# Performance work log

Hardware: AMD Instinct MI355X
Metric: run time of the kernel (lower is better)

## Reference

```python
"""Four post-norm (DeepNorm) layers of a chunk-causal hybrid streaming encoder trunk.

Each layer: x -> LN(alpha*x + W_o[ sig(g_a)*up_a(HGRN2(x)) + sig(g_b)*up_b(S5(x)) ])
            x -> LN(alpha*x + PEER(x))
Input  x: (BATCH, SEQ, D_MODEL) float32.
Output  : (BATCH, SEQ, D_MODEL).
"""
import math
import jax, jax.numpy as jnp
from jax import lax
import numpy as np

D_MODEL = 2048
BATCH = 1
SEQ = 8192
DEPTH = 4

CHUNK = 64
A_HEADS = 8
A_KDIM = 128
A_VDIM = 128
A_KWIDTH = A_HEADS * A_KDIM
A_VWIDTH = A_HEADS * A_VDIM
B_GROUPS = 64
B_GROUP_CH = 16
B_STATE = 64
B_WIDTH = B_GROUPS * B_GROUP_CH
S5_DT_MIN = 1e-3
S5_DT_MAX = 1e-1
S5_EIG_CLIP = -1e-4
IN_SIZES = (A_KWIDTH, A_KWIDTH, A_VWIDTH, A_VWIDTH, B_WIDTH, D_MODEL, D_MODEL)
IN_COLS = sum(IN_SIZES)
IN_SPLITS = tuple(int(v) for v in np.cumsum(IN_SIZES)[:-1])
P_HEADS = 8
P_QDIM = 256
P_HALF = P_QDIM // 2
P_NKEYS = 128
P_NEXP = P_NKEYS * P_NKEYS
P_TOPK = 16
P_BLOCK = 128
ALPHA = (2.0 * DEPTH) ** 0.25
BETA = (8.0 * DEPTH) ** -0.25
LN_EPS = 1e-5
RMS_EPS = 1e-6


def layer_norm(x, g, b):
    xf = x.astype(jnp.float32)
    mu = jnp.mean(xf, axis=-1, keepdims=True)
    var = jnp.mean(jnp.square(xf - mu), axis=-1, keepdims=True)
    y = (xf - mu) * lax.rsqrt(var + LN_EPS) * g.astype(jnp.float32) + b.astype(jnp.float32)
    return y.astype(x.dtype)


def hgrn2_lower_bounds(lb_logits):
    p = jax.nn.softmax(lb_logits.astype(jnp.float32), axis=0)
    c = jnp.cumsum(p, axis=0)
    return c - c[0:1]


def hgrn2_mixer(q, fz, i, g, lb, norm_g):
    bsz, L, _ = q.shape
    nc = L // CHUNK
    f32 = jnp.float32
    q = q.astype(f32); fz = fz.astype(f32); i = i.astype(f32)
    logf = jnp.logaddexp(jnp.log(lb), jnp.log1p(-lb) + jax.nn.log_sigmoid(fz))
    k = -jnp.expm1(logf)

    def to_chunks(t, d):
        return jnp.moveaxis(t.reshape(bsz, nc, CHUNK, A_HEADS, d), 1, 0)

    qc = to_chunks(q, A_KDIM)
    kc = to_chunks(k, A_KDIM)
    vc = to_chunks(i, A_VDIM)
    bc = jnp.cumsum(to_chunks(logf, A_KDIM), axis=2)
    mask = jnp.tril(jnp.ones((CHUNK, CHUNK), dtype=bool))[None, :, :, None, None]

    def step(S, inp):
        qq, kk, vv, bb = inp
        b_last = bb[:, -1]
        o_inter = jnp.einsum('bthd,bhdv->bthv', qq * jnp.exp(bb), S)
        diff = bb[:, :, None] - bb[:, None, :]
        decay = jnp.exp(jnp.where(mask, diff, -jnp.inf))
        att = jnp.sum(qq[:, :, None] * kk[:, None, :] * decay, axis=-1)
        o_intra = jnp.einsum('btsh,bshv->bthv', att, vv)
        k_tail = kk * jnp.exp(b_last[:, None] - bb)
        S = jnp.exp(b_last)[..., None] * S + jnp.einsum('bshd,bshv->bhdv', k_tail, vv)
        return S, o_inter + o_intra

    S0 = jnp.zeros((bsz, A_HEADS, A_KDIM, A_VDIM), f32)
    _, o = lax.scan(step, S0, (qc, kc, vc, bc))
    o = jnp.moveaxis(o, 0, 1).reshape(bsz, L, A_HEADS, A_VDIM)
    o = o * lax.rsqrt(jnp.mean(jnp.square(o), axis=-1, keepdims=True) + RMS_EPS)
    o = o * norm_g.astype(f32).reshape(A_HEADS, A_VDIM)
    o = o.reshape(bsz, L, A_VWIDTH) * jax.nn.sigmoid(g.astype(f32))
    return o


def _complex_affine_combine(e1, e2):
    a1r, a1i, b1r, b1i = e1
    a2r, a2i, b2r, b2i = e2
    ar = a2r * a1r - a2i * a1i
    ai = a2r * a1i + a2i * a1r
    br = a2r * b1r - a2i * b1i + b2r
    bi = a2r * b1i + a2i * b1r + b2i
    return ar, ai, br, bi


def s5_mixer(u, lam_re, lam_im, log_step, b_re, b_im, c_re, c_im, d, w_glu):
    bsz, L, _ = u.shape
    f32 = jnp.float32
    uf = u.astype(f32).reshape(bsz, L, B_GROUPS, B_GROUP_CH)
    lr = jnp.minimum(lam_re.astype(f32), S5_EIG_CLIP)
    li = lam_im.astype(f32)
    dt = jnp.exp(log_step.astype(f32))[:, None]
    mag = jnp.exp(lr * dt)
    ar = mag * jnp.cos(li * dt)
    ai = mag * jnp.sin(li * dt)
    den = lr * lr + li * li
    nr = ar - 1.0
    zr = (nr * lr + ai * li) / den
    zi = (ai * lr - nr * li) / den
    br_, bi_ = b_re.astype(f32), b_im.astype(f32)
    bbr = zr[..., None] * br_ - zi[..., None] * bi_
    bbi = zr[..., None] * bi_ + zi[..., None] * br_
    bur = jnp.einsum('blgn,gpn->blgp', uf, bbr)
    bui = jnp.einsum('blgn,gpn->blgp', uf, bbi)
    a_r = jnp.broadcast_to(ar, bur.shape)
    a_i = jnp.broadcast_to(ai, bui.shape)
    _, _, xr, xi = lax.associative_scan(_complex_affine_combine, (a_r, a_i, bur, bui), axis=1)
    y = (jnp.einsum('blgp,gnp->blgn', xr, c_re.astype(f32))
         - jnp.einsum('blgp,gnp->blgn', xi, c_im.astype(f32))
         + d.astype(f32) * uf)
    y = jax.nn.gelu(y).reshape(bsz, L, B_WIDTH)
    h = y @ w_glu.astype(f32)
    return h[..., :B_WIDTH] * jax.nn.sigmoid(h[..., B_WIDTH:])


def peer_ffn(x, w_q, keys, u_tab, v_tab):
    bsz, L, _ = x.shape
    f32 = jnp.float32
    q = (x @ w_q).astype(f32).reshape(bsz, L, P_HEADS, P_QDIM)
    kf = keys.astype(f32)
    s1 = jnp.einsum('blhd,hnd->blhn', q[..., :P_HALF], kf[:, 0])
    s2 = jnp.einsum('blhd,hnd->blhn', q[..., P_HALF:], kf[:, 1])
    v1, i1 = lax.top_k(s1, P_TOPK)
    v2, i2 = lax.top_k(s2, P_TOPK)
    cand = (v1[..., :, None] + v2[..., None, :]).reshape(bsz, L, P_HEADS, P_TOPK * P_TOPK)
    cid = (i1[..., :, None] * P_NKEYS + i2[..., None, :]).reshape(bsz, L, P_HEADS, P_TOPK * P_TOPK)
    vals, pos = lax.top_k(cand, P_TOPK)
    eid = jnp.take_along_axis(cid, pos, axis=-1)
    gate = jax.nn.softmax(vals, axis=-1).astype(x.dtype)
    nb = L // P_BLOCK

    def blocks(t):
        return jnp.moveaxis(t.reshape((bsz, nb, P_BLOCK) + t.shape[2:]), 1, 0)

    def block_fn(args):
        xb, eb, gb = args
        ue = jnp.take(u_tab, eb, axis=0)
        ve = jnp.take(v_tab, eb, axis=0)
        act = jax.nn.gelu(jnp.einsum('btd,bthkd->bthk', xb, ue)) * gb
        return jnp.einsum('bthk,bthkd->btd', act, ve).astype(x.dtype)

    y = lax.map(block_fn, (blocks(x), blocks(eid), blocks(gate)))
    return jnp.moveaxis(y, 0, 1).reshape(bsz, L, D_MODEL)


def setup_inputs(seed: int = 0) -> dict:
    key = jax.random.key(seed)
    ks = jax.random.split(key, 24)
    f32 = jnp.float32
    nrm = lambda k, s, sc: jax.random.normal(k, s, f32) * sc
    n_idx = jnp.arange(B_STATE, dtype=f32) * math.pi
    return {
        'x': nrm(ks[0], (BATCH, SEQ, D_MODEL), 1.0),
        'w_in': nrm(ks[1], (DEPTH, D_MODEL, IN_COLS), D_MODEL ** -0.5),
        'hgrn_lb_logits': nrm(ks[2], (DEPTH, A_KWIDTH), 0.1),
        'hgrn_norm_g': 1.0 + nrm(ks[3], (DEPTH, A_VWIDTH), 0.02),
        's5_lambda_re': -0.5 + nrm(ks[4], (DEPTH, B_GROUPS, B_STATE), 0.01),
        's5_lambda_im': n_idx + nrm(ks[5], (DEPTH, B_GROUPS, B_STATE), 0.01),
        's5_log_step': jax.random.uniform(ks[6], (DEPTH, B_GROUPS), f32, math.log(S5_DT_MIN), math.log(S5_DT_MAX)),
        's5_b_re': nrm(ks[7], (DEPTH, B_GROUPS, B_STATE, B_GROUP_CH), (2.0 * B_GROUP_CH) ** -0.5),
        's5_b_im': nrm(ks[8], (DEPTH, B_GROUPS, B_STATE, B_GROUP_CH), (2.0 * B_GROUP_CH) ** -0.5),
        's5_c_re': nrm(ks[9], (DEPTH, B_GROUPS, B_GROUP_CH, B_STATE), (2.0 * B_STATE) ** -0.5),
        's5_c_im': nrm(ks[10], (DEPTH, B_GROUPS, B_GROUP_CH, B_STATE), (2.0 * B_STATE) ** -0.5),
        's5_d': nrm(ks[11], (DEPTH, B_GROUPS, B_GROUP_CH), 1.0),
        's5_w_glu': nrm(ks[12], (DEPTH, B_WIDTH, 2 * B_WIDTH), B_WIDTH ** -0.5),
        'w_up_a': nrm(ks[13], (DEPTH, A_VWIDTH, D_MODEL), BETA * A_VWIDTH ** -0.5),
        'w_up_b': nrm(ks[14], (DEPTH, B_WIDTH, D_MODEL), BETA * B_WIDTH ** -0.5),
        'w_o': nrm(ks[15], (DEPTH, D_MODEL, D_MODEL), BETA * D_MODEL ** -0.5),
        'ln1_g': 1.0 + nrm(ks[16], (DEPTH, D_MODEL), 0.02),
        'ln1_b': nrm(ks[17], (DEPTH, D_MODEL), 0.02),
        'peer_w_q': nrm(ks[18], (DEPTH, D_MODEL, P_HEADS * P_QDIM), D_MODEL ** -0.5),
        'peer_keys': nrm(ks[19], (DEPTH, P_HEADS, 2, P_NKEYS, P_HALF), P_HALF ** -0.5),
        'peer_u': nrm(ks[20], (DEPTH, P_NEXP, D_MODEL), D_MODEL ** -0.5),
        'peer_v': nrm(ks[21], (DEPTH, P_NEXP, D_MODEL), BETA * D_MODEL ** -0.5),
        'ln2_g': 1.0 + nrm(ks[22], (DEPTH, D_MODEL), 0.02),
        'ln2_b': nrm(ks[23], (DEPTH, D_MODEL), 0.02),
    }


def reference(x, w_in, hgrn_lb_logits, hgrn_norm_g, s5_lambda_re, s5_lambda_im, s5_log_step,
              s5_b_re, s5_b_im, s5_c_re, s5_c_im, s5_d, s5_w_glu, w_up_a, w_up_b, w_o,
              ln1_g, ln1_b, peer_w_q, peer_keys, peer_u, peer_v, ln2_g, ln2_b):
    lbs = hgrn2_lower_bounds(hgrn_lb_logits)
    for l in range(DEPTH):
        proj = x @ w_in[l]
        qa, fa, ia, ga, ub, gate_a, gate_b = jnp.split(proj, IN_SPLITS, axis=-1)
        oa = hgrn2_mixer(qa, fa, ia, ga, lbs[l], hgrn_norm_g[l]).astype(x.dtype)
        ob = s5_mixer(ub, s5_lambda_re[l], s5_lambda_im[l], s5_log_step[l], s5_b_re[l], s5_b_im[l],
                      s5_c_re[l], s5_c_im[l], s5_d[l], s5_w_glu[l]).astype(x.dtype)
        merged = (jax.nn.sigmoid(gate_a) * (oa @ w_up_a[l])
                  + jax.nn.sigmoid(gate_b) * (ob @ w_up_b[l]))
        x = layer_norm(ALPHA * x + merged @ w_o[l], ln1_g[l], ln1_b[l])
        y = peer_ffn(x, peer_w_q[l], peer_keys[l], peer_u[l], peer_v[l])
        x = layer_norm(ALPHA * x + y, ln2_g[l], ln2_b[l])
    return x
```

## Files before the change

### kernel.hip

```cpp
#include <hip/hip_runtime.h>
#include <cstdio>
#include <cstdint>

#define LAS __attribute__((address_space(3)))
#define GAS __attribute__((address_space(1)))
typedef unsigned short bf16;
typedef unsigned v4u __attribute__((ext_vector_type(4)));
typedef unsigned v2u __attribute__((ext_vector_type(2)));
typedef float f32x4 __attribute__((ext_vector_type(4)));
typedef float f32x2 __attribute__((ext_vector_type(2)));
typedef short bf16x8 __attribute__((ext_vector_type(8)));
typedef short s16x4 __attribute__((ext_vector_type(4)));

#ifndef ONE_LAUNCH
#define ONE_LAUNCH 1
#endif

constexpr int T = 8192, D = 2048, DEPTH = 4, NIN = 9216;
constexpr int AW = 1024;
constexpr int NCH = 128;
constexpr float ALPHA = 1.6817928305074290f;
constexpr float LN_EPS = 1e-5f, RMS_EPS = 1e-6f;
constexpr int NEXP = 16384;
constexpr int LP = 160;
// ... 18 lines not shown
constexpr size_t WS_X1   = WS_X32 + 64 * MiB;
constexpr size_t WS_XB   = WS_X1 + 64 * MiB;
constexpr size_t WS_Q    = WS_XB + 32 * MiB;
constexpr size_t WS_KK   = WS_Q + 16 * MiB;
constexpr size_t WS_V    = WS_KK + 16 * MiB;
constexpr size_t WS_SG   = WS_V + 16 * MiB;
constexpr size_t WS_UB   = WS_SG + 16 * MiB;
constexpr size_t WS_LOGF = WS_UB + 16 * MiB;
constexpr size_t WS_GR   = WS_LOGF + 32 * MiB;
constexpr size_t WS_GB   = WS_GR + 32 * MiB;
constexpr size_t WS_U    = WS_GB + 32 * MiB;
constexpr size_t WS_SP   = WS_U + 64 * MiB;
constexpr size_t WS_BL   = WS_SP + 32 * MiB;
constexpr size_t WS_XLOC = WS_BL + 1 * MiB;
constexpr size_t WS_XS   = WS_XLOC + 4 * MiB;
constexpr size_t WS_OAB  = WS_XS + 4 * MiB;
constexpr size_t WS_YB   = WS_OAB + 32 * MiB;
constexpr size_t WS_MG   = WS_YB + 16 * MiB;
constexpr size_t WS_R    = WS_MG + 32 * MiB;
constexpr size_t WS_SC   = WS_R + 64 * MiB;
constexpr size_t WS_TBU  = WS_SC + 64 * MiB;
constexpr size_t WS_TBV  = WS_TBU + 256 * MiB;
constexpr size_t WS_SEID = WS_TBV + 256 * MiB;
constexpr size_t WS_SGATE= WS_SEID + 6 * MiB;
constexpr size_t WS_PACK = WS_SGATE + 4 * MiB;
constexpr size_t WS_START= WS_PACK + 6 * MiB;
constexpr size_t WS_PACK2= WS_START + 1 * MiB;
constexpr size_t WS_XBS  = WS_PACK2 + 13 * MiB;
constexpr size_t WS_END  = WS_XBS + 32 * MiB;
constexpr size_t WS_XH = WS_XBS;
constexpr size_t WS_XQ = WS_X1;
constexpr size_t WS_SX = WS_X1 + 16 * MiB;
constexpr size_t WS_SU = WS_X1 + 17 * MiB;
constexpr size_t WS_RH = WS_R;

constexpr int CW_TMO = 0, CW_CODE = 1;
constexpr int CW_BAR = 4096;

constexpr int RING_BYTES = 131072;
constexpr int LDSCTL_OFF = RING_BYTES, MISC_OFF = LDSCTL_OFF + 320;
constexpr int LDS_BYTES = 147456;

#define LDS_WAIT() asm volatile("s_waitcnt lgkmcnt(0)" ::: "memory")
#define VM_WAIT() asm volatile("s_waitcnt vmcnt(0)" ::: "memory")
__device__ __forceinline__ unsigned cvt_pk_bf16(float lo, float hi) { unsigned r; asm volatile("v_cvt_pk_bf16_f32 %0, %1, %2" : "=v"(r) : "v"(lo), "v"(hi)); return r; }
typedef _Float16 h2_t __attribute__((ext_vector_type(2)));
__device__ __forceinline__ unsigned cvt_pk_f16a(float lo, float hi) { unsigned r; asm volatile("v_cvt_pk_f16_f32 %0, %1, %2" : "=v"(r) : "v"(lo), "v"(hi)); return r; }
__device__ __forceinline__ unsigned cvt_pk_f16(float lo, float hi) { h2_t p; p.x = (_Float16)lo; p.y = (_Float16)hi; return __builtin_bit_cast(unsigned, p); }
__device__ __forceinline__ float dot2h(unsigned a, unsigned b, float c) { return __builtin_amdgcn_fdot2(__builtin_bit_cast(h2_t, a), __builtin_bit_cast(h2_t, b), c, false); }
__device__ __forceinline__ unsigned pkfmah(unsigned a, unsigned b, unsigned c) { return __builtin_bit_cast(unsigned, __builtin_elementwise_fma(__builtin_bit_cast(h2_t, a), __builtin_bit_cast(h2_t, b), __builtin_bit_cast(h2_t, c))); }
__device__ __forceinline__ float bf_lo(unsigned u) { return __uint_as_float(u << 16); }
__device__ __forceinline__ float bf_hi(unsigned u) { return __uint_as_float(u & 0xffff0000u); }
__device__ __forceinline__ float bf2f(bf16 b) { return __uint_as_float(((unsigned)b) << 16); }
__device__ __forceinline__ bf16 f2bf(float f) { return (bf16)(cvt_pk_bf16(f, 0.f) & 0xffffu); }
__device__ __forceinline__ float fexp(float x) { return __builtin_amdgcn_exp2f(x * 1.4426950408889634f); }
__device__ __forceinline__ float flog(float x) { return __builtin_amdgcn_logf(x) * 0.6931471805599453f; }
__device__ __forceinline__ float frcp(float x) { return __builtin_amdgcn_rcpf(x); }
__device__ __forceinline__ float gelu_tanh(float x) {
    const float u = 1.5957691216057308f * (x + 0.044715f * x * x * x);
    const float uc = fminf(fmaxf(u, -60.f), 60.f);
    return x * frcp(1.f + fexp(-uc));
}
__device__ __forceinline__ int lane_id() { int r; asm volatile("v_mbcnt_lo_u32_b32 %0, -1, 0\n\tv_mbcnt_hi_u32_b32 %0, -1, %0" : "=v"(r)); return r; }
__device__ __forceinline__ float wave_sum(float v) {
#pragma unroll
    for (int o = 1; o < 64; o <<= 1) v += __shfl_xor(v, o);
// ... 16 lines not shown

struct Unit { int pm, pn; };
struct Gemm { const bf16_t* A; const bf16_t* Bt; int M, N, K, lda, ldb, bkoff; long blstride; };

struct StaticOrder {
    int nM, nN, nwg, G, c;
    __host__ __device__ void init(int M, int N, int G_, int c_) { nM = M / BM; nN = N / BM; nwg = nM * nN; G = G_; c = c_; }
    __host__ __device__ bool next(int i, Unit& u) const {
        const long L = (long)i * G + c; if (L >= nwg) return false;
        int wgid = (int)L; { const int q = nwg / NXCD, r = nwg % NXCD, xcd = wgid % NXCD, off = wgid / NXCD; wgid = (xcd < r ? xcd * (q + 1) : r * (q + 1) + (xcd - r) * q) + off; }
        const int nig = WGM * nN, gid = wgid / nig, fm = gid * WGM, gsz = (nM - fm) < WGM ? (nM - fm) : WGM;
        u.pm = fm + ((wgid % nig) % gsz); u.pn = (wgid % nig) / gsz; return true;
    }
    __device__ __forceinline__ void a_ready(const Unit&) const {}
    __device__ __forceinline__ void done(const Unit&) const {}
};

struct OffOrder {
    StaticOrder b; int pn0;
    __device__ void init(int M, int N, int G_, int c_, int pn0_) { b.init(M, N, G_, c_); pn0 = pn0_; }
    __device__ bool next(int i, Unit& u) const { if (!b.next(i, u)) return false; u.pn += pn0; return true; }
    __device__ __forceinline__ void a_ready(const Unit&) const {}
    __device__ __forceinline__ void done(const Unit&) const {}
};
struct PairOrder {
    int c, c0, nN, nwg;
    __device__ bool next(int i, Unit& u) const { if (c < c0 || i >= 2) return false; const int id = (c - c0) * 2 + i; if (id >= nwg) return false; u.pm = id / nN; u.pn = id % nN; return true; }
    __device__ __forceinline__ void a_ready(const Unit&) const {}
    __device__ __forceinline__ void done(const Unit&) const {}
};
typedef f32x4 Acc[2][2][4][2];

typedef _Float16 f16x8 __attribute__((ext_vector_type(8)));
template <class Epi, class Sched, bool ALIGN_EPI = false, bool F16 = false, bool ASL = false>
__device__ __forceinline__ void gemm_phase(PG8_LAS unsigned char* lds, const Gemm g, const Sched& S, const Epi& E, int wv) {
    int tid_ = wv * 64 + lane_id(); asm volatile("" : "+v"(tid_));
    const int tid = tid_, wid = __builtin_amdgcn_readfirstlane(tid >> 6), lane = tid & 63, wr = wid >> 2, wc = wid & 3, fr = lane & 15, fq = lane >> 4;
    const int K = g.K, nt = K / BK;
    unsigned voffA[2], voffB[2];
#pragma unroll
    for (int i = 0; i < 2; ++i) { int R, C; stage_rc(tid * 16 + i * 8192, R, C); const int Rb = Epi::PERM ? ((R & ~31) + perm32(R & 31)) : R;
        voffA[i] = ASL ? (unsigned)(((C >> 5) * g.lda + R) * 64 + (C & 31) * 2) : (unsigned)(R * g.lda + C) * 2u; voffB[i] = (unsigned)(Rb * g.ldb + C) * 2u; }
    const size_t kstep = (size_t)(BK * 2), kstepA = ASL ? (size_t)g.lda * 128 : (size_t)(BK * 2);
    const size_t hstepA = ASL ? (size_t)HALF * 64 : (size_t)HALF * g.lda * 2, hstepB = (size_t)HALF * g.ldb * 2;
    const size_t tstepA = 2 * hstepA, tstepB = 2 * hstepB;
    const unsigned ldsw = (unsigned)wid * 1024u;
    const int aoff = lds_byte(wr * 64 + fr, fq * 8), boff = lds_byte(wc * 32 + fr, fq * 8);
#define PG8_SA(b, h) (((b) * 2 + (h)) * HTB)
#define PG8_SB(b, h) ((4 + (b) * 2 + (h)) * HTB)
#define PG8_STAGE(bufoff, gbase, voff) do { _Pragma("unroll") for (int _i = 0; _i < 2; ++_i) \
        __builtin_amdgcn_global_load_lds((const unsigned*)((const char*)(gbase) + (voff)[_i]), (PG8_LAS unsigned*)(lds + (bufoff) + ldsw + _i * 8192), 16, 0, 0); } while (0)
#define PG8_LDA(dst, b, h) do { _Pragma("unroll") for (int m = 0; m < 4; ++m) _Pragma("unroll") for (int k = 0; k < 2; ++k) dst[m][k] = *(const PG8_LAS bf16x8*)(lds + PG8_SA(b, h) + aoff + m * 2048 + k * 1024); } while (0)
#define PG8_LDB(dst, b, h) do { _Pragma("unroll") for (int n = 0; n < 2; ++n) _Pragma("unroll") for (int k = 0; k < 2; ++k) dst[n][k] = *(const PG8_LAS bf16x8*)(lds + PG8_SB(b, h) + boff + n * 2048 + k * 1024); } while (0)
#define PG8_MMA(ai, bj, At, Bt) do { __builtin_amdgcn_s_setprio(1); _Pragma("unroll") for (int m = 0; m < 4; ++m) _Pragma("unroll") for (int n = 0; n < 2; ++n) _Pragma("unroll") for (int k = 0; k < 2; ++k) \
        { if constexpr (F16) acc[ai][bj][m][n] = __builtin_amdgcn_mfma_f32_16x16x32_f16(__builtin_bit_cast(f16x8, Bt[n][k]), __builtin_bit_cast(f16x8, At[m][k]), acc[ai][bj][m][n], 0, 0, 0); \
          else acc[ai][bj][m][n] = __builtin_amdgcn_mfma_f32_16x16x32_bf16(Bt[n][k], At[m][k], acc[ai][bj][m][n], 0, 0, 0); } __builtin_amdgcn_s_setprio(0); } while (0)
#define PG8_WAIT_V(n) asm volatile("s_waitcnt vmcnt(" #n ")" ::: "memory")
#define PG8_WAIT_L(n) asm volatile("s_waitcnt lgkmcnt(" #n ")" ::: "memory")
#define PG8_BAR __builtin_amdgcn_s_barrier()
#define PG8_SCHED __builtin_amdgcn_sched_barrier(0)
    Unit cur, nxt; int ui = 0;
    if (!S.next(0, cur)) return;
    Acc acc;
#pragma unroll
    for (int a = 0; a < 2; ++a)
#pragma unroll
        for (int b = 0; b < 2; ++b)
#pragma unroll
            for (int m = 0; m < 4; ++m)
#pragma unroll
                for (int n = 0; n < 2; ++n) acc[a][b][m][n] = (f32x4){0.f, 0.f, 0.f, 0.f};
    bf16x8 At[4][2], B0[2][2], B1[2][2];
    const char* cA = (const char*)g.A + (size_t)cur.pm * tstepA;
    const char* cB = (const char*)g.Bt + (size_t)cur.pn * tstepB + ((size_t)(cur.pm & 7) * g.bkoff + (size_t)(cur.pm >> 3) * g.blstride) * 2;
    S.a_ready(cur);
    PG8_STAGE(PG8_SB(0, 0), cB, voffB); PG8_STAGE(PG8_SB(0, 1), cB + hstepB, voffB); PG8_STAGE(PG8_SA(0, 0), cA, voffA); PG8_STAGE(PG8_SA(0, 1), cA + hstepA, voffA);
    if (wr == 1) PG8_BAR;
    PG8_WAIT_V(2); PG8_BAR;
    PG8_STAGE(PG8_SB(1, 0), cB + kstep, voffB); PG8_STAGE(PG8_SA(1, 0), cA + kstepA, voffA); PG8_STAGE(PG8_SB(1, 1), cB + hstepB + kstep, voffB);
    PG8_WAIT_V(6); PG8_BAR;
    for (;;) {
        const bool has_next = S.next(ui + 1, nxt);
        const char* nA = has_next ? (const char*)g.A + (size_t)nxt.pm * tstepA : cA;
        const char* nB = has_next ? (const char*)g.Bt + (size_t)nxt.pn * tstepB + ((size_t)(nxt.pm & 7) * g.bkoff + (size_t)(nxt.pm >> 3) * g.blstride) * 2 : cB;
        for (int t = 0; t < nt; t += 2) {
            const bool last = (t == nt - 2);
            const char* a1 = cA + (size_t)(t + 1) * kstepA;
            const char* a2 = last ? nA : cA + (size_t)(t + 2) * kstepA; const char* b2 = last ? nB : cB + (size_t)(t + 2) * kstep;
// ... 50 lines not shown
#pragma unroll
            for (int m = 0; m < 4; ++m)
#pragma unroll
                for (int bj = 0; bj < 2; ++bj) xw[m][bj] = *(const v4u*)(XS + ((size_t)(sl0 + bj * 4) * T + (row0 + ai * HALF + m * 16)) * 32 + 8 * fq);
#pragma unroll
            for (int m = 0; m < 4; ++m) {
#pragma unroll
                for (int bj = 0; bj < 2; ++bj) { const size_t eo = ((size_t)(sl0 + bj * 4) * T + (row0 + ai * HALF + m * 16)) * 32 + 8 * fq;
                    const f32x4 v0 = acc[ai][bj][m][0], v1 = acc[ai][bj][m][1];
                    const unsigned a0 = xw[m][bj].x, a1 = xw[m][bj].y, a2 = xw[m][bj].z, a3 = xw[m][bj].w;
                    const h2_t x0 = __builtin_bit_cast(h2_t, a0), x1 = __builtin_bit_cast(h2_t, a1), x2 = __builtin_bit_cast(h2_t, a2), x3 = __builtin_bit_cast(h2_t, a3);
                    v4u w; w.x = cvt_pk_f16a(v0[0] + ALPHA * (float)x0.x, v0[1] + ALPHA * (float)x0.y); w.y = cvt_pk_f16a(v0[2] + ALPHA * (float)x1.x, v0[3] + ALPHA * (float)x1.y);
                    w.z = cvt_pk_f16a(v1[0] + ALPHA * (float)x2.x, v1[1] + ALPHA * (float)x2.y); w.w = cvt_pk_f16a(v1[2] + ALPHA * (float)x3.x, v1[3] + ALPHA * (float)x3.y);
                    *(v4u*)(RS + eo) = w; } }
        }
    }
};
struct EpiF16 {
    static constexpr bool PERM = true, HAS_MID = false;
    bf16_t* O; int ldc;
    __device__ __forceinline__ void operator()(const Acc& acc, const Unit& u, int wr, int wc, int fr, int fq) const {
        vlaunder(fr, fq);
        const int row0 = u.pm * BM + wr * 64 + fr, col0 = u.pn * BM + wc * 32 + 8 * fq;
#pragma unroll
        for (int ai = 0; ai < 2; ++ai)
#pragma unroll
            for (int m = 0; m < 4; ++m) { bf16_t* rowp = O + (size_t)(row0 + ai * HALF + m * 16) * ldc + col0;
#pragma unroll
                for (int bj = 0; bj < 2; ++bj) { const f32x4 v0 = acc[ai][bj][m][0], v1 = acc[ai][bj][m][1];
                    v4u w; w.x = cvt_pk_f16a(v0[0], v0[1]); w.y = cvt_pk_f16a(v0[2], v0[3]); w.z = cvt_pk_f16a(v1[0], v1[1]); w.w = cvt_pk_f16a(v1[2], v1[3]);
                    *(v4u*)(rowp + bj * HALF) = w; } }
    }
};
struct EpiBf16 {
    static constexpr bool PERM = true, HAS_MID = false;
    bf16_t* O; int ldc;
    __device__ __forceinline__ void operator()(const Acc& acc, const Unit& u, int wr, int wc, int fr, int fq) const {
        vlaunder(fr, fq);
        const int row0 = u.pm * BM + wr * 64 + fr, col0 = u.pn * BM + wc * 32 + 8 * fq;
#pragma unroll
        for (int ai = 0; ai < 2; ++ai)
#pragma unroll
            for (int m = 0; m < 4; ++m) { bf16_t* rowp = O + (size_t)(row0 + ai * HALF + m * 16) * ldc + col0;
#pragma unroll
                for (int bj = 0; bj < 2; ++bj) { const f32x4 v0 = acc[ai][bj][m][0], v1 = acc[ai][bj][m][1];
                    v4u w; w.x = cvt_pk_bf16(v0[0], v0[1]); w.y = cvt_pk_bf16(v0[2], v0[3]); w.z = cvt_pk_bf16(v1[0], v1[1]); w.w = cvt_pk_bf16(v1[2], v1[3]);
                    *(v4u*)(rowp + bj * HALF) = w; } }
    }
};
struct EpiIn {
    static constexpr bool PERM = true, HAS_MID = false;
    bf16_t *Q, *KK, *V, *SG, *UB, *GR, *GB; float* LOGF; const float* lb;
    __device__ __forceinline__ void operator()(const Acc& acc, const Unit& u, int wr, int wc, int fr, int fq) const {
        vlaunder(fr, fq);
        const int row0 = u.pm * BM + wr * 64 + fr;
        const int pn = u.pn;
        if (pn >= 20) {
            const int col0 = (pn - 20) * 128 + wc * 32 + 8 * fq;
#pragma unroll
            for (int ai = 0; ai < 2; ++ai)
#pragma unroll
                for (int m = 0; m < 4; ++m) { const size_t ro = (size_t)(row0 + ai * HALF + m * 16) * 2048 + col0;
                    float rr[8], gg[8];
#pragma unroll
                    for (int n = 0; n < 2; ++n)
#pragma unroll
// ... 334 lines not shown
        for (int task = F.tid; task < 65 * 16; task += 512) {
            const int n = task & 15, idx = task >> 4;
            float sm[16];
#pragma unroll
            for (int m = 0; m < 16; ++m) sm[m] = 0.f;
            if (idx > 0) { const int dl = idx - 1;
#pragma unroll 4
                for (int p = 0; p < 64; ++p) { const f32x2 av = *(const LAS f32x2*)(AP + (dl * 64 + p) * 2); const float c_r = CR[n * 64 + p], c_i = CI[n * 64 + p];
                    const float car = c_r * av[0] - c_i * av[1], cai = c_r * av[1] + c_i * av[0];
#pragma unroll
                    for (int q = 0; q < 8; ++q) { const f32x4 b4 = *(const LAS f32x4*)(BL + p * 32 + q * 4); sm[2 * q] += car * b4[0] - cai * b4[1]; sm[2 * q + 1] += car * b4[2] - cai * b4[3]; } }
                if (dl == 0) { const float dv = SDL[n];
#pragma unroll
                    for (int m = 0; m < 16; ++m) sm[m] += (m == n) ? dv : 0.f; } }
            v4u w0, w1; w0.x = cvt_pk_bf16(sm[0], sm[1]); w0.y = cvt_pk_bf16(sm[2], sm[3]); w0.z = cvt_pk_bf16(sm[4], sm[5]); w0.w = cvt_pk_bf16(sm[6], sm[7]);
            w1.x = cvt_pk_bf16(sm[8], sm[9]); w1.y = cvt_pk_bf16(sm[10], sm[11]); w1.z = cvt_pk_bf16(sm[12], sm[13]); w1.w = cvt_pk_bf16(sm[14], sm[15]);
            bf16* kp = KM + ((size_t)lg * 65 * 16 + task) * 16; *(v4u*)kp = w0; *(v4u*)(kp + 8) = w1; }
        for (int it = F.tid; it < 128 * 64 * 2; it += 512) {
            const int m0 = (it & 1) * 8, sidx = (it >> 1) & 63, pp = it >> 7, p = pp & 63;
            const f32x2 av = *(const LAS f32x2*)(AP + ((63 - sidx) * 64 + p) * 2); const float pr = av[0], pi = av[1];
            float o[8];
#pragma unroll
            for (int j = 0; j < 4; ++j) { const f32x4 b4 = *(const LAS f32x4*)(BL + p * 32 + m0 * 2 + j * 4);
                o[2 * j] = (pp < 64) ? (pr * b4[0] - pi * b4[1]) : (pr * b4[1] + pi * b4[0]); o[2 * j + 1] = (pp < 64) ? (pr * b4[2] - pi * b4[3]) : (pr * b4[3] + pi * b4[2]); }
            v4u w; w.x = cvt_pk_bf16(o[0], o[1]); w.y = cvt_pk_bf16(o[2], o[3]); w.z = cvt_pk_bf16(o[4], o[5]); w.w = cvt_pk_bf16(o[6], o[7]); *(v4u*)(PM + ((size_t)lg * 16384 + it) * 8) = w; }
        for (int it = F.tid; it < 1024 * 16; it += 512) {
            const int pp0 = (it & 15) * 8, n = (it >> 4) & 15, tau = it >> 8, p0 = pp0 & 63;
            float o[8];
#pragma unroll
            for (int j = 0; j < 8; ++j) { const f32x2 av = *(const LAS f32x2*)(AP + ((tau + 1) * 64 + p0 + j) * 2); const float c_r = CR[n * 64 + p0 + j], c_i = CI[n * 64 + p0 + j];
                o[j] = (pp0 < 64) ? (c_r * av[0] - c_i * av[1]) : -(c_r * av[1] + c_i * av[0]); }
            v4u w; w.x = cvt_pk_bf16(o[0], o[1]); w.y = cvt_pk_bf16(o[2], o[3]); w.z = cvt_pk_bf16(o[4], o[5]); w.w = cvt_pk_bf16(o[6], o[7]); *(v4u*)(E + ((size_t)lg * 16384 + it) * 8) = w; }
        __syncthreads();
    }
}
constexpr int HG_BL = 0, HG_TOT = 33792, HG_VT = 35840, HG_KT = 54272, HG_RED = 72704;
constexpr int KSP = 136, HG_KS = 73728, HG_QT = HG_KS + 64 * KSP * 2, HG_QH = HG_QT + 64 * KSP * 2;
static_assert(HG_QH + 64 * KSP * 2 <= RING_BYTES, "hgrn_out LDS map");
constexpr int BLP = 132, VTP = 72;
__device__ __forceinline__ void hg_cumsum(const Frame& F, const float* LOGF, int c, int h) {
    LAS float* bL = (LAS float*)(F.lds + HG_BL); LAS float* tot = (LAS float*)(F.lds + HG_TOT);
    const int d = F.tid & 127, seg = F.tid >> 7;
    const float* src = LOGF + (size_t)(c * 64 + seg * 16) * AW + h * 128 + d;
    float lf[16];
#pragma unroll
    for (int i = 0; i < 16; ++i) lf[i] = src[(size_t)i * AW];
#pragma unroll
    for (int i = 1; i < 16; ++i) lf[i] += lf[i - 1];
    tot[seg * 128 + d] = lf[15];
    __syncthreads();
    float off = 0.f;
#pragma unroll
    for (int s2 = 0; s2 < 3; ++s2) off += (s2 < seg) ? tot[s2 * 128 + d] : 0.f;
#pragma unroll
    for (int i = 0; i < 16; ++i) bL[(seg * 16 + i) * BLP + d] = lf[i] + off;
}
__device__ __forceinline__ void hg_load_vt(const Frame& F, const bf16* V, int c, int h) {
    LAS bf16* VT = (LAS bf16*)(F.lds + HG_VT);
    const int s = F.lane, vb = F.wave * 16;
    const v4u* src = (const v4u*)(V + (size_t)(c * 64 + s) * AW + h * 128 + vb);
    const v4u w0 = src[0], w1 = src[1];
    const unsigned ww[8] = {w0.x, w0.y, w0.z, w0.w, w1.x, w1.y, w1.z, w1.w};
#pragma unroll
    for (int j = 0; j < 8; ++j) { VT[(vb + 2 * j) * VTP + s] = (bf16)(ww[j] & 0xffffu); VT[(vb + 2 * j + 1) * VTP + s] = (bf16)(ww[j] >> 16); }
}
__device__ __forceinline__ void phase_hgrn_local(const Frame& F0, int l) {
// ... 645 lines not shown
#ifndef PHMASK
#define PHMASK 0xFFF
#endif
#define EN(i) ((PHMASK >> (i)) & 1)
#ifndef RPT
#define RPT 0
#endif
#define REP(i) for (int _r = 0; _r <= ((RPT >> (i)) & 1); ++_r)
#define IN(k) (lo <= (k) && (k) < hi)
#define SEAM(k) do { if (IN((k) + 1)) xcd_barrier(bar, F.wave); } while (0)

    if (EN(10) && IN(0)) { REP(13) { phase_prologue_a(F); } SEAM(0); }
    if (EN(11) && IN(1)) REP(14) {
        phase_prologue_b(F);
        unsigned char* ws = opqg(args.ws);
        int kc = 256; asm volatile("" : "+s"(kc));
        pg8::Gemm g{(const bf16*)(ws + WS_BK), (const bf16*)(ws + WS_WQB), DEPTH * 2048, 2048, kc, 256, 2048, 256, (long)2048 * 2048};
        pg8::StaticOrder S; S.init(DEPTH * 2048, 2048, F.G, (int)blockIdx.x);
        pg8::EpiF16 E{(bf16*)(ws + WS_WPQ), 2048};
        pg8::gemm_phase<pg8::EpiF16, pg8::StaticOrder, true>(F.lds, g, S, E, F.wave);
        if (_r == ((RPT >> 14) & 1)) SEAM(1);
    }
    for (int l = 0; l < DEPTH; ++l) {
        const int pb = 2 + l * PH_PER_LAYER;
        if (EN(0) && IN(pb + 0)) REP(0) {
            unsigned char* ws = opqg(args.ws);
            pg8::Gemm g{(const bf16*)(ws + WS_XH), (const bf16*)(ws + WS_WIN) + (size_t)l * NIN * D, T, NIN, D, T, D, 0, 0};
            pg8::StaticOrder S; S.init(T, (F.G == 256) ? 32 * 256 : NIN, F.G, (int)blockIdx.x);
            pg8::EpiIn E{(bf16*)(ws + WS_Q), (bf16*)(ws + WS_KK), (bf16*)(ws + WS_V), (bf16*)(ws + WS_SG), (bf16*)(ws + WS_UB), (bf16*)(ws + WS_GR), (bf16*)(ws + WS_GB),
                         (float*)(ws + WS_LOGF), (const float*)(ws + WS_LB) + l * AW};
            pg8::gemm_phase<pg8::EpiIn, pg8::StaticOrder, true, true, true>(F.lds, g, S, E, F.wave);
            if (_r == ((RPT >> 0) & 1)) SEAM(pb + 0);
        }
        if (EN(1) && IN(pb + 1)) { REP(1) { REP(17) { phase_hgrn_local(F, l); } REP(18) { phase_s5_local(F, l); } } SEAM(pb + 1); }
        if (EN(2) && IN(pb + 2)) { REP(2) { phase_scan(F, l); } SEAM(pb + 2); }
        if (EN(3) && IN(pb + 3)) { REP(3) { REP(15) { phase_hgrn_out(F, l); } REP(16) { phase_s5_out(F, l); } } SEAM(pb + 3); }
        if (EN(4) && IN(pb + 4)) REP(4) {
            unsigned char* ws = opqg(args.ws);
            if (F.G == 256 && blockIdx.x < 128) {
                pg8::Gemm g{(const bf16*)(ws + WS_XH), (const bf16*)(ws + WS_WIN) + (size_t)l * NIN * D, T, NIN, D, T, D, 0, 0};
                pg8::OffOrder S; S.init(T, 4 * 256, F.G, (int)blockIdx.x, 32);
                pg8::EpiIn E{(bf16*)(ws + WS_Q), (bf16*)(ws + WS_KK), (bf16*)(ws + WS_V), (bf16*)(ws + WS_SG), (bf16*)(ws + WS_UB), (bf16*)(ws + WS_GR), (bf16*)(ws + WS_GB),
                             (float*)(ws + WS_LOGF), (const float*)(ws + WS_LB) + l * AW};
                pg8::gemm_phase<pg8::EpiIn, pg8::OffOrder, true, true, true>(F.lds, g, S, E, F.wave);
            } else {
                pg8::Gemm g{(const bf16*)(ws + WS_YB), (const bf16*)(ws + WS_WGLU) + (size_t)l * 2048 * 1024, T, 2048, 1024, 1024, 1024, 0, 0};
                pg8::EpiGlu E{(bf16*)(ws + WS_OAB) + 1024, 2048};
                if (F.G == 256) { pg8::PairOrder S{(int)blockIdx.x, 128, 8, 256}; pg8::gemm_phase<pg8::EpiGlu, pg8::PairOrder, true>(F.lds, g, S, E, F.wave); }
                else { pg8::StaticOrder S; S.init(T, 2048, F.G, (int)blockIdx.x); pg8::gemm_phase<pg8::EpiGlu, pg8::StaticOrder, true>(F.lds, g, S, E, F.wave); }
            }
            if (_r == ((RPT >> 4) & 1)) SEAM(pb + 4);
        }
        if (EN(5) && IN(pb + 5)) REP(5) {
            unsigned char* ws = opqg(args.ws);
            pg8::Gemm g{(const bf16*)(ws + WS_OAB), (const bf16*)(ws + WS_WUP) + (size_t)l * 2048 * 2048, T, 2048, 2048, 2048, 2048, 0, 0};
            pg8::StaticOrder S; S.init(T, 2048, F.G, (int)blockIdx.x);
            pg8::EpiUp E{(bf16*)(ws + WS_MG), (const bf16*)(ws + WS_GR), (const bf16*)(ws + WS_GB)};
            pg8::gemm_phase<pg8::EpiUp, pg8::StaticOrder, true>(F.lds, g, S, E, F.wave);
            if (_r == ((RPT >> 5) & 1)) SEAM(pb + 5);
        }
        if (EN(6) && IN(pb + 6)) REP(6) {
            unsigned char* ws = opqg(args.ws);
            pg8::Gemm g{(const bf16*)(ws + WS_MG), (const bf16*)(ws + WS_WO) + (size_t)l * 2048 * 2048, T, 2048, 2048, 2048, 2048, 0, 0};
            pg8::StaticOrder S; S.init(T, 2048, F.G, (int)blockIdx.x);
            pg8::EpiResH E{(bf16*)(ws + WS_RH), (const bf16*)(ws + WS_XH)};
            pg8::gemm_phase<pg8::EpiResH, pg8::StaticOrder, true>(F.lds, g, S, E, F.wave);
            if (_r == ((RPT >> 6) & 1)) SEAM(pb + 6);
        }
        if (EN(7) && IN(pb + 7)) { REP(7) { phase_ln(F, l, 0); } SEAM(pb + 7); }
        if (EN(8) && IN(pb + 8)) REP(8) {
            unsigned char* ws = opqg(args.ws);
            pg8::Gemm g{(const bf16*)(ws + WS_XH), (const bf16*)(ws + WS_WPQ) + (size_t)l * 2048 * 2048, T, 2048, 2048, T, 2048, 0, 0};
            pg8::StaticOrder S; S.init(T, 2048, F.G, (int)blockIdx.x);
            pg8::EpiBf16 E{(bf16*)(ws + WS_SC), 2048};
            pg8::gemm_phase<pg8::EpiBf16, pg8::StaticOrder, true, true, true>(F.lds, g, S, E, F.wave);
            if (_r == ((RPT >> 8) & 1)) SEAM(pb + 8);
        }
        if (EN(9) && IN(pb + 9)) { REP(9) { phase_topk(F, l); } SEAM(pb + 9); }
        if (EN(9) && IN(pb + 10)) { REP(10) { phase_peer_u(F, l); } SEAM(pb + 10); }
        if (EN(9) && IN(pb + 11)) { REP(11) { phase_peer_v(F, l); } SEAM(pb + 11); }
        if (EN(9) && IN(pb + 12)) { REP(12) { phase_ln(F, l, 1); } SEAM(pb + 12); }
    }
#undef IN
#undef SEAM
}

extern "C" void kernel_launch(void* const* d_in, const int* in_sizes, int n_in, void* d_out, int out_size, void* d_ws, size_t ws_size, hipStream_t stream) {
    static int grid = 0;
    if (grid == 0) {
        if (n_in != 24 || out_size != T * D || ws_size < WS_END) { fprintf(stderr, "kernel_launch: unexpected sizes (n_in %d out %d ws %zu need %zu)\n", n_in, out_size, ws_size, (size_t)WS_END); grid = -1; return; }
        int dev = 0, cus = 0, per_cu = 0;
        if (hipGetDevice(&dev) != hipSuccess || hipDeviceGetAttribute(&cus, hipDeviceAttributeMultiprocessorCount, dev) != hipSuccess) { grid = -1; return; }
        if (hipFuncSetAttribute((const void*)fwd_kernel, hipFuncAttributeMaxDynamicSharedMemorySize, LDS_BYTES) != hipSuccess) { fprintf(stderr, "kernel_launch: hipFuncSetAttribute failed\n"); grid = -1; return; }
        if (hipOccupancyMaxActiveBlocksPerMultiprocessor(&per_cu, (const void*)fwd_kernel, 512, LDS_BYTES) != hipSuccess || per_cu < 1)
            fprintf(stderr, "kernel_launch: occupancy query reports %d\n", per_cu);
        (void)hipGetLastError();
        grid = cus;
    }
    if (grid < 0) return;
    if (hipMemsetAsync((char*)d_ws + WS_CTL, 0, CTL_ZERO_BYTES, stream) != hipSuccess) return;
    Args a{};
    for (int i = 0; i < 24; ++i) a.in[i] = (const float*)d_in[i];
    a.out = (float*)d_out; a.ws = (unsigned char*)d_ws;
#if ONE_LAUNCH
    a.ph_lo = 0; a.ph_hi = N_PHASES;
    hipLaunchKernelGGL(fwd_kernel, dim3(grid), dim3(512), LDS_BYTES, stream, a);
#else
    for (int p = 0; p < N_PHASES; ++p) { a.ph_lo = p; a.ph_hi = p + 1; hipLaunchKernelGGL(fwd_kernel, dim3(grid), dim3(512), LDS_BYTES, stream, a); }
// ... 3 lines not shown
```

Before: 5.161 ms.

## Run PEER query projection as int8 MFMA GEMM with per-row scales

Switches the PEER query projection GEMM from f16 MFMA to int8 MFMA (16x16x64). The weights are quantized in-kernel to int8 with per-output-row absmax scales during the first layer's local phase. The activations come from the int8-quantized buffer with per-row scales, and a new epilogue dequantizes the int32 accumulators to bf16. This halves operand bytes and uses the higher-throughput int8 matrix path, at the cost of a one-time weight quantization pass and reduced precision in the routing scores.

```diff
diff --git a/kernel.hip b/kernel.hip
--- a/kernel.hip
+++ b/kernel.hip
@@ -74,6 +74,8 @@
 constexpr size_t WS_XQ = WS_X1;
 constexpr size_t WS_SX = WS_X1 + 16 * MiB;
 constexpr size_t WS_SU = WS_X1 + 17 * MiB;
+constexpr size_t WS_SW = WS_X1 + 18 * MiB;
+constexpr size_t WS_WP8 = WS_WQB;
 constexpr size_t WS_RH = WS_R;
 
 constexpr int CW_TMO = 0, CW_CODE = 1;
@@ -156,7 +158,8 @@
 typedef f32x4 Acc[2][2][4][2];
 
 typedef _Float16 f16x8 __attribute__((ext_vector_type(8)));
-template <class Epi, class Sched, bool ALIGN_EPI = false, bool F16 = false, bool ASL = false>
+typedef int i32x4 __attribute__((ext_vector_type(4)));
+template <class Epi, class Sched, bool ALIGN_EPI = false, bool F16 = false, bool ASL = false, bool I8 = false>
 __device__ __forceinline__ void gemm_phase(PG8_LAS unsigned char* lds, const Gemm g, const Sched& S, const Epi& E, int wv) {
     int tid_ = wv * 64 + lane_id(); asm volatile("" : "+v"(tid_));
     const int tid = tid_, wid = __builtin_amdgcn_readfirstlane(tid >> 6), lane = tid & 63, wr = wid >> 2, wc = wid & 3, fr = lane & 15, fq = lane >> 4;
@@ -177,7 +180,8 @@
 #define PG8_LDA(dst, b, h) do { _Pragma("unroll") for (int m = 0; m < 4; ++m) _Pragma("unroll") for (int k = 0; k < 2; ++k) dst[m][k] = *(const PG8_LAS bf16x8*)(lds + PG8_SA(b, h) + aoff + m * 2048 + k * 1024); } while (0)
 #define PG8_LDB(dst, b, h) do { _Pragma("unroll") for (int n = 0; n < 2; ++n) _Pragma("unroll") for (int k = 0; k < 2; ++k) dst[n][k] = *(const PG8_LAS bf16x8*)(lds + PG8_SB(b, h) + boff + n * 2048 + k * 1024); } while (0)
 #define PG8_MMA(ai, bj, At, Bt) do { __builtin_amdgcn_s_setprio(1); _Pragma("unroll") for (int m = 0; m < 4; ++m) _Pragma("unroll") for (int n = 0; n < 2; ++n) _Pragma("unroll") for (int k = 0; k < 2; ++k) \
-        { if constexpr (F16) acc[ai][bj][m][n] = __builtin_amdgcn_mfma_f32_16x16x32_f16(__builtin_bit_cast(f16x8, Bt[n][k]), __builtin_bit_cast(f16x8, At[m][k]), acc[ai][bj][m][n], 0, 0, 0); \
+        { if constexpr (I8) acc[ai][bj][m][n] = __builtin_bit_cast(f32x4, __builtin_amdgcn_mfma_i32_16x16x64_i8(__builtin_bit_cast(i32x4, Bt[n][k]), __builtin_bit_cast(i32x4, At[m][k]), __builtin_bit_cast(i32x4, acc[ai][bj][m][n]), 0, 0, 0)); \
+          else if constexpr (F16) acc[ai][bj][m][n] = __builtin_amdgcn_mfma_f32_16x16x32_f16(__builtin_bit_cast(f16x8, Bt[n][k]), __builtin_bit_cast(f16x8, At[m][k]), acc[ai][bj][m][n], 0, 0, 0); \
           else acc[ai][bj][m][n] = __builtin_amdgcn_mfma_f32_16x16x32_bf16(Bt[n][k], At[m][k], acc[ai][bj][m][n], 0, 0, 0); } __builtin_amdgcn_s_setprio(0); } while (0)
 #define PG8_WAIT_V(n) asm volatile("s_waitcnt vmcnt(" #n ")" ::: "memory")
 #define PG8_WAIT_L(n) asm volatile("s_waitcnt lgkmcnt(" #n ")" ::: "memory")
@@ -294,6 +298,30 @@
                     *(v4u*)(rowp + bj * HALF) = w; } }
     }
 };
+struct EpiSc8 {
+    static constexpr bool PERM = true, HAS_MID = false;
+    bf16_t* O; const float* SXp; const float* SWp;
+    __device__ __forceinline__ void operator()(const Acc& acc, const Unit& u, int wr, int wc, int fr, int fq) const {
+        vlaunder(fr, fq);
+        const int row0 = u.pm * BM + wr * 64 + fr, col0 = u.pn * BM + wc * 32 + 8 * fq;
+        f32x4 sw[2][2]; float sx[2][4];
+#pragma unroll
+        for (int bj = 0; bj < 2; ++bj) { sw[bj][0] = *(const f32x4*)(SWp + col0 + bj * HALF); sw[bj][1] = *(const f32x4*)(SWp + col0 + bj * HALF + 4); }
+#pragma unroll
+        for (int ai = 0; ai < 2; ++ai)
+#pragma unroll
+            for (int m = 0; m < 4; ++m) sx[ai][m] = SXp[row0 + ai * HALF + m * 16];
+#pragma unroll
+        for (int ai = 0; ai < 2; ++ai)
+#pragma unroll
+            for (int m = 0; m < 4; ++m) { bf16_t* rowp = O + (size_t)(row0 + ai * HALF + m * 16) * 2048 + col0;
+#pragma unroll
+                for (int bj = 0; bj < 2; ++bj) { const i32x4 i0 = __builtin_bit_cast(i32x4, acc[ai][bj][m][0]), i1 = __builtin_bit_cast(i32x4, acc[ai][bj][m][1]);
+                    const f32x4 v0 = (f32x4){(float)i0[0], (float)i0[1], (float)i0[2], (float)i0[3]} * sx[ai][m] * sw[bj][0], v1 = (f32x4){(float)i1[0], (float)i1[1], (float)i1[2], (float)i1[3]} * sx[ai][m] * sw[bj][1];
+                    v4u w; w.x = cvt_pk_bf16(v0[0], v0[1]); w.y = cvt_pk_bf16(v0[2], v0[3]); w.z = cvt_pk_bf16(v1[0], v1[1]); w.w = cvt_pk_bf16(v1[2], v1[3]);
+                    *(v4u*)(rowp + bj * HALF) = w; } }
+    }
+};
 struct EpiBf16 {
     static constexpr bool PERM = true, HAS_MID = false;
     bf16_t* O; int ldc;
@@ -694,6 +722,31 @@
                 o[j] = (pp0 < 64) ? (c_r * av[0] - c_i * av[1]) : -(c_r * av[1] + c_i * av[0]); }
             v4u w; w.x = cvt_pk_bf16(o[0], o[1]); w.y = cvt_pk_bf16(o[2], o[3]); w.z = cvt_pk_bf16(o[4], o[5]); w.w = cvt_pk_bf16(o[6], o[7]); *(v4u*)(E + ((size_t)lg * 16384 + it) * 8) = w; }
         __syncthreads();
+    }
+}
+__device__ __forceinline__ void phase_quant_wpq(const Frame& F0) {
+    Frame F = F0; F.tid = F.wave * 64 + lane_id(); asm volatile("" : "+v"(F.tid)); F.lane = F.tid & 63;
+    unsigned char* ws = opqg(F.ws);
+    const bf16* WPQ = (const bf16*)(ws + WS_WPQ); unsigned char* W8 = ws + WS_WP8; float* SW = (float*)(ws + WS_SW);
+    for (int row = F.vcu * 8 + F.wave; row < DEPTH * 2048; row += F.G * 8) {
+        v4u w[4]; float vf[32]; float m = 0.f;
+#pragma unroll
+        for (int k = 0; k < 4; ++k) w[k] = *(const v4u*)(WPQ + (size_t)row * 2048 + (k * 64 + F.lane) * 8);
+#pragma unroll
+        for (int k = 0; k < 4; ++k) { const unsigned ww[4] = {w[k].x, w[k].y, w[k].z, w[k].w};
+#pragma unroll
+            for (int x = 0; x < 4; ++x) { const h2_t hv = __builtin_bit_cast(h2_t, ww[x]); vf[8 * k + 2 * x] = (float)hv.x; vf[8 * k + 2 * x + 1] = (float)hv.y; m = fmaxf(m, fmaxf(fabsf((float)hv.x), fabsf((float)hv.y))); } }
+#pragma unroll
+        for (int o = 1; o < 64; o <<= 1) m = fmaxf(m, __shfl_xor(m, o));
+        const float inv = (m > 0.f) ? 127.f / m : 0.f;
+        if (F.lane == 0) SW[row] = (m > 0.f) ? m * (1.f / 127.f) : 1.f;
+#pragma unroll
+        for (int k = 0; k < 4; ++k) { int q[8];
+#pragma unroll
+            for (int x = 0; x < 8; ++x) q[x] = (int)__builtin_rintf(vf[8 * k + x] * inv);
+            v2u o; o.x = (unsigned)(q[0] & 255) | ((unsigned)(q[1] & 255) << 8) | ((unsigned)(q[2] & 255) << 16) | ((unsigned)q[3] << 24);
+            o.y = (unsigned)(q[4] & 255) | ((unsigned)(q[5] & 255) << 8) | ((unsigned)(q[6] & 255) << 16) | ((unsigned)q[7] << 24);
+            *(v2u*)(W8 + (size_t)row * 2048 + (k * 64 + F.lane) * 8) = o; }
     }
 }
 constexpr int HG_BL = 0, HG_TOT = 33792, HG_VT = 35840, HG_KT = 54272, HG_RED = 72704;
@@ -1405,7 +1458,7 @@
             pg8::gemm_phase<pg8::EpiIn, pg8::StaticOrder, true, true, true>(F.lds, g, S, E, F.wave);
             if (_r == ((RPT >> 0) & 1)) SEAM(pb + 0);
         }
-        if (EN(1) && IN(pb + 1)) { REP(1) { REP(17) { phase_hgrn_local(F, l); } REP(18) { phase_s5_local(F, l); } } SEAM(pb + 1); }
+        if (EN(1) && IN(pb + 1)) { REP(1) { REP(17) { phase_hgrn_local(F, l); } REP(18) { phase_s5_local(F, l); } } if (l == 0) phase_quant_wpq(F); SEAM(pb + 1); }
         if (EN(2) && IN(pb + 2)) { REP(2) { phase_scan(F, l); } SEAM(pb + 2); }
         if (EN(3) && IN(pb + 3)) { REP(3) { REP(15) { phase_hgrn_out(F, l); } REP(16) { phase_s5_out(F, l); } } SEAM(pb + 3); }
         if (EN(4) && IN(pb + 4)) REP(4) {
@@ -1443,10 +1496,10 @@
         if (EN(7) && IN(pb + 7)) { REP(7) { phase_ln(F, l, 0); } SEAM(pb + 7); }
         if (EN(8) && IN(pb + 8)) REP(8) {
             unsigned char* ws = opqg(args.ws);
-            pg8::Gemm g{(const bf16*)(ws + WS_XH), (const bf16*)(ws + WS_WPQ) + (size_t)l * 2048 * 2048, T, 2048, 2048, T, 2048, 0, 0};
+            pg8::Gemm g{(const bf16*)(ws + WS_XQ), (const bf16*)(ws + WS_WP8) + (size_t)l * 2048 * 1024, T, 2048, 1024, T, 1024, 0, 0};
             pg8::StaticOrder S; S.init(T, 2048, F.G, (int)blockIdx.x);
-            pg8::EpiBf16 E{(bf16*)(ws + WS_SC), 2048};
-            pg8::gemm_phase<pg8::EpiBf16, pg8::StaticOrder, true, true, true>(F.lds, g, S, E, F.wave);
+            pg8::EpiSc8 E{(bf16*)(ws + WS_SC), (const float*)(ws + WS_SX), (const float*)(ws + WS_SW) + l * 2048};
+            pg8::gemm_phase<pg8::EpiSc8, pg8::StaticOrder, true, false, true, true>(F.lds, g, S, E, F.wave);
             if (_r == ((RPT >> 8) & 1)) SEAM(pb + 8);
         }
         if (EN(9) && IN(pb + 9)) { REP(9) { phase_topk(F, l); } SEAM(pb + 9); }
```

After: 5.000 ms. -3.1%, faster.
